# Kernel optimization log

Measured on AMD Instinct MI355X. Metric: run time of the kernel, lower is better.

Reference implementation:

```python
import math
import jax
import jax.numpy as jnp
from jax import lax
import numpy as np

D_MODEL = 1024
BATCH = 4
SEQ = 8192
DEPTH = 2

HEAD_DIM = 64
SB_HEADS = 4
MOBA_HEADS = 4
NSA_HEADS = 8
NSA_KV_GROUPS = 2
NSA_HPG = NSA_HEADS // NSA_KV_GROUPS
N_BRANCHES = 3
SB_WIDTH = SB_HEADS * HEAD_DIM
MOBA_WIDTH = MOBA_HEADS * HEAD_DIM
NSA_WIDTH = NSA_HEADS * HEAD_DIM
NSA_KV_WIDTH = NSA_KV_GROUPS * HEAD_DIM
N_IN = 3 * SB_WIDTH + 3 * MOBA_WIDTH + NSA_WIDTH + 6 * NSA_KV_WIDTH + N_BRANCHES * NSA_HEADS + N_BRANCHES * D_MODEL

SB_Q_BLOCK = 128
SPARSE_Q_BLOCK = 64
MOBA_BLOCK = 256
MOBA_TOPK = 3
CMP_BLOCK = 32
CMP_STRIDE = 16
CMP_HIDDEN = 4 * HEAD_DIM
SLC_BLOCK = 64
SLC_TOPN = 16
WINDOW = 512
N_BUCKETS = 32
REL_MAX_DISTANCE = 128
N_BIAS_HEADS = MOBA_HEADS + NSA_HEADS
D_FF = -(-8 * D_MODEL // (3 * 256)) * 256
NORM_EPS = 1e-6
NEG = -1e30
BIG = 1e30
TINY = 1e-30


def rms_norm(x, g):
    xf = x.astype(jnp.float32)
    y = xf * lax.rsqrt(jnp.mean(xf * xf, axis=-1, keepdims=True) + NORM_EPS)
    return (y * g.astype(jnp.float32)).astype(x.dtype)


def masked_softmax(logits, mask):
    l = jnp.where(mask, logits.astype(jnp.float32), NEG)
    p = jnp.where(mask, jnp.exp(l - jnp.max(l, axis=-1, keepdims=True)), 0.0)
    return p / jnp.maximum(jnp.sum(p, axis=-1, keepdims=True), TINY)


def t5_bucket(dist):
    n = jnp.maximum(dist, 0)
    max_exact = N_BUCKETS // 2
    nf = jnp.maximum(n, 1).astype(jnp.float32)
    large = max_exact + (jnp.log(nf / max_exact) / math.log(REL_MAX_DISTANCE / max_exact) * (N_BUCKETS - max_exact)).astype(jnp.int32)
    large = jnp.minimum(large, N_BUCKETS - 1)
    return jnp.where(n < max_exact, n, large)


def to_heads(t, n_heads):
    b, s, _ = t.shape
    return t.reshape(b, s, n_heads, HEAD_DIM).transpose(0, 2, 1, 3)


def from_heads(t):
    b, h, s, d = t.shape
    return t.transpose(0, 2, 1, 3).reshape(b, s, h * d)


def stick_breaking_attention(q, k, v):
    s_len = q.shape[2]
    scale = HEAD_DIM ** -0.5
    outs = []
    for blk in range(s_len // SB_Q_BLOCK):
        q0 = blk * SB_Q_BLOCK
        kl = q0 + SB_Q_BLOCK
        z = jnp.einsum('bhqd,bhkd->bhqk', q[:, :, q0:kl], k[:, :, :kl]).astype(jnp.float32) * scale
        causal = jnp.arange(kl)[None, :] < (q0 + jnp.arange(SB_Q_BLOCK))[:, None]
        log_stay = jnp.where(causal, jax.nn.log_sigmoid(-z), 0.0)
        log_after = lax.cumsum(log_stay, axis=3, reverse=True) - log_stay
        a = jnp.where(causal, jnp.exp(jax.nn.log_sigmoid(z) + log_after), 0.0)
        outs.append(jnp.einsum('bhqk,bhkd->bhqd', a.astype(v.dtype), v[:, :, :kl]))
    return jnp.concatenate(outs, axis=2)


def moba_attention(q, k, v, tbl):
    b, h, s_len, d = q.shape
    qb = SPARSE_Q_BLOCK
    nblk = -(-s_len // MOBA_BLOCK)
    pad = nblk * MOBA_BLOCK - s_len
    kp = jnp.pad(k, ((0, 0), (0, 0), (0, pad), (0, 0)))
    vp = jnp.pad(v, ((0, 0), (0, 0), (0, pad), (0, 0)))
    kb = kp.reshape(b, h, nblk, MOBA_BLOCK, d)
    vb = vp.reshape(b, h, nblk, MOBA_BLOCK, d)
    kmean = jnp.mean(kb.astype(jnp.float32), axis=3).astype(k.dtype)
    topk = min(MOBA_TOPK, nblk)
    scale = HEAD_DIM ** -0.5
    bi = jnp.arange(b)[:, None, None, None]
    hi = jnp.arange(h)[None, :, None, None]
    hb = jnp.arange(h)[None, :, None, None, None]
    in_blk = jnp.arange(MOBA_BLOCK)
    blk_ids = jnp.arange(nblk)

    def chunk(c):
        q0 = c * qb
        tpos = q0 + jnp.arange(qb)
        cur = q0 // MOBA_BLOCK
        qc = lax.dynamic_slice_in_dim(q, q0, qb, axis=2)
        score = jnp.einsum('bhqd,bhnd->bhqn', qc, kmean).astype(jnp.float32)
        score = jnp.where(blk_ids < cur, score, NEG)
        _, idx = lax.top_k(score, topk)
        k_sel = kb[bi, hi, idx]
        v_sel = vb[bi, hi, idx]
        pos_sel = idx[..., None] * MOBA_BLOCK + in_blk
        l_sel = jnp.einsum('bhqd,bhqnkd->bhqnk', qc, k_sel).astype(jnp.float32) * scale
        l_sel = l_sel + tbl[hb, t5_bucket(tpos[:, None, None] - pos_sel)]
        own0 = cur * MOBA_BLOCK
        k_own = lax.dynamic_slice_in_dim(kp, own0, MOBA_BLOCK, axis=2)
        v_own = lax.dynamic_slice_in_dim(vp, own0, MOBA_BLOCK, axis=2)
        dist_own = tpos[:, None] - (own0 + in_blk)[None, :]
        l_own = jnp.einsum('bhqd,bhkd->bhqk', qc, k_own).astype(jnp.float32) * scale + tbl[:, t5_bucket(dist_own)]
        m_sel = jnp.broadcast_to((jnp.arange(topk) < cur)[:, None], (topk, MOBA_BLOCK)).reshape(topk * MOBA_BLOCK)
        mask = jnp.concatenate([jnp.broadcast_to(m_sel, (qb, topk * MOBA_BLOCK)), dist_own >= 0], axis=-1)
        logits = jnp.concatenate([l_sel.reshape(b, h, qb, topk * MOBA_BLOCK), l_own], axis=-1)
        p = masked_softmax(logits, mask)
        p_sel = p[..., :topk * MOBA_BLOCK].reshape(b, h, qb, topk, MOBA_BLOCK).astype(v.dtype)
        p_own = p[..., topk * MOBA_BLOCK:].astype(v.dtype)
        return jnp.einsum('bhqnk,bhqnkd->bhqd', p_sel, v_sel) + jnp.einsum('bhqk,bhkd->bhqd', p_own, v_own)

    o = lax.map(chunk, jnp.arange(s_len // qb))
    return o.transpose(1, 2, 0, 3, 4).reshape(b, h, s_len, d)


def nsa_compress(t, pos, w1, w2):
    b, g, s_len, d = t.shape
    n_cmp = (s_len - CMP_BLOCK) // CMP_STRIDE + 1
    idx = np.arange(n_cmp)[:, None] * CMP_STRIDE + np.arange(CMP_BLOCK)[None, :]
    blocks = (t[:, :, idx] + pos).reshape(b, g, n_cmp, CMP_BLOCK * d)
    return jax.nn.gelu(blocks @ w1) @ w2


def nsa_attention(q, k_cmp, v_cmp, k_slc, v_slc, k_win, v_win, gates, k_cmp_norm, cmp_pos, cmp_w1, cmp_w2, tbl):
    b, g, hpg, s_len, d = q.shape
    qb = SPARSE_Q_BLOCK
    scale = HEAD_DIM ** -0.5
    n_cmp = (s_len - CMP_BLOCK) // CMP_STRIDE + 1
    cmp_start = np.arange(n_cmp) * CMP_STRIDE
    cmp_end = jnp.asarray(cmp_start + CMP_BLOCK - 1)
    kc = rms_norm(nsa_compress(k_cmp, cmp_pos[0], cmp_w1[0], cmp_w2[0]), k_cmp_norm)
    vc = nsa_compress(v_cmp, cmp_pos[1], cmp_w1[1], cmp_w2[1])
    n_slc = s_len // SLC_BLOCK
    slc_start = np.arange(n_slc) * SLC_BLOCK
    overlap = jnp.asarray(((cmp_start[:, None] < slc_start[None, :] + SLC_BLOCK)
                           & (cmp_start[:, None] + CMP_BLOCK > slc_start[None, :])).astype(np.float32))
    n_sel = min(SLC_TOPN, n_slc)
    ks_blk = k_slc.reshape(b, g, n_slc, SLC_BLOCK, d)
    vs_blk = v_slc.reshape(b, g, n_slc, SLC_BLOCK, d)
    kw_pad = jnp.pad(k_win, ((0, 0), (0, 0), (WINDOW, 0), (0, 0)))
    vw_pad = jnp.pad(v_win, ((0, 0), (0, 0), (WINDOW, 0), (0, 0)))
    bi = jnp.arange(b)[:, None, None, None]
    gi = jnp.arange(g)[None, :, None, None]
    gb = jnp.arange(g)[None, :, None, None, None, None]
    hb = jnp.arange(hpg)[None, None, :, None, None, None]
    blk_ids = jnp.arange(n_slc)
    in_blk = jnp.arange(SLC_BLOCK)
    win_off = jnp.arange(qb + WINDOW)

    def chunk(c):
        q0 = c * qb
        tpos = q0 + jnp.arange(qb)
        qc = lax.dynamic_slice_in_dim(q, q0, qb, axis=3)
        dist_c = tpos[:, None] - cmp_end[None, :]
        l_c = jnp.einsum('bghqd,bgnd->bghqn', qc, kc).astype(jnp.float32) * scale + tbl[:, :, t5_bucket(dist_c)]
        p_c = masked_softmax(l_c, dist_c >= 0)
        o_c = jnp.einsum('bghqn,bgnd->bghqd', p_c.astype(vc.dtype), vc)
        imp = jnp.einsum('bghqn,nm->bgqm', p_c, overlap)
        cur = tpos // SLC_BLOCK
        forced = (blk_ids == 0) | (blk_ids == cur[:, None]) | (blk_ids == cur[:, None] - 1)
        score = jnp.where(forced, BIG, imp)
        score = jnp.where(blk_ids <= cur[:, None], score, NEG)
        _, sidx = lax.top_k(score, n_sel)
        k_sel = ks_blk[bi, gi, sidx]
        v_sel = vs_blk[bi, gi, sidx]
        dist_s = tpos[:, None, None] - (sidx[..., None] * SLC_BLOCK + in_blk)
        l_s = jnp.einsum('bghqd,bgqnkd->bghqnk', qc, k_sel).astype(jnp.float32) * scale
        l_s = l_s + tbl[gb, hb, t5_bucket(dist_s)[:, :, None]]
        p_s = masked_softmax(l_s.reshape(b, g, hpg, qb, n_sel * SLC_BLOCK),
                             (dist_s >= 0).reshape(b, g, 1, qb, n_sel * SLC_BLOCK))
        o_s = jnp.einsum('bghqnk,bgqnkd->bghqd', p_s.reshape(b, g, hpg, qb, n_sel, SLC_BLOCK).astype(v_sel.dtype), v_sel)
        kwin = lax.dynamic_slice_in_dim(kw_pad, q0, qb + WINDOW, axis=2)
        vwin = lax.dynamic_slice_in_dim(vw_pad, q0, qb + WINDOW, axis=2)
        pos_w = q0 - WINDOW + win_off
        dist_w = tpos[:, None] - pos_w[None, :]
        m_w = (dist_w >= 0) & (dist_w < WINDOW) & (pos_w >= 0)[None, :]
        l_w = jnp.einsum('bghqd,bgkd->bghqk', qc, kwin).astype(jnp.float32) * scale + tbl[:, :, t5_bucket(dist_w)]
        p_w = masked_softmax(l_w, m_w)
        o_w = jnp.einsum('bghqk,bgkd->bghqd', p_w.astype(vwin.dtype), vwin)
        return o_c, o_s, o_w

    o_c, o_s, o_w = lax.map(chunk, jnp.arange(s_len // qb))

    def unchunk(o):
        return o.transpose(1, 2, 3, 0, 4, 5).reshape(b, g, hpg, s_len, d)

    return gates[0] * unchunk(o_c) + gates[1] * unchunk(o_s) + gates[2] * unchunk(o_w)


def split_points():
    widths = [SB_WIDTH] * 3 + [MOBA_WIDTH] * 3 + [NSA_WIDTH] + [NSA_KV_WIDTH] * 6 + [N_BRANCHES * NSA_HEADS, N_BRANCHES * D_MODEL]
    return [int(p) for p in np.cumsum(widths)[:-1]]


def hybrid_layer(x, rel_bias, attn_norm, w_in, moba_q_norm, moba_k_norm, nsa_q_norm, nsa_k_norm,
                 nsa_cmp_pos, nsa_cmp_w1, nsa_cmp_w2, w_branch, w_out, ffn_norm, w_gate_up, w_down):
    b, s_len, _ = x.shape
    h = rms_norm(x, attn_norm)
    (sb_q, sb_k, sb_v, mb_q, mb_k, mb_v, ns_q, ns_kc, ns_vc, ns_ks, ns_vs, ns_kw, ns_vw,
     ns_gate, br_gate) = jnp.split(h @ w_in, split_points(), axis=-1)
    tbl = rel_bias.T
    o_a = from_heads(stick_breaking_attention(to_heads(sb_q, SB_HEADS), to_heads(sb_k, SB_HEADS), to_heads(sb_v, SB_HEADS)))
    o_b = from_heads(moba_attention(rms_norm(to_heads(mb_q, MOBA_HEADS), moba_q_norm),
# ... rest of the reference not shown
```

## Files before the change

### kernel.hip

```cpp
#include <hip/hip_runtime.h>
#include <hip/hip_cooperative_groups.h>
#include <cstdio>
#include <cstdint>
namespace cg = cooperative_groups;
namespace pg8 {
#define PG8_LAS __attribute__((address_space(3)))
typedef unsigned short bf16_t;
typedef short bf16x8 __attribute__((ext_vector_type(8)));
typedef float f32x4 __attribute__((ext_vector_type(4)));
typedef unsigned u32x4 __attribute__((ext_vector_type(4)));
constexpr int BM = 256, BK = 64, HALF = 128, HTB = HALF * BK * 2  , STAGE_BYTES = 8 * HTB, NXCD = 8, WGM = 8;

__host__ __device__ __forceinline__ int lds_byte(int r, int c) { const int st = (r >> 4) * 2 + (c >> 5), rr = r & 15, cc = c & 31, ob = rr * 64 + cc * 2; return st * 1024 + (ob ^ (((ob >> 9) & 1) << 5)); }
__host__ __device__ __forceinline__ void stage_rc(int b, int& R, int& C) { const int st = b / 1024, sb = b % 1024, swz = sb ^ (((sb >> 9) & 1) << 5); R = (st >> 1) * 16 + swz / 64; C = (st & 1) * 32 + (swz % 64) / 2; }
__host__ __device__ __forceinline__ int perm32(int rho) { const int n = rho >> 4, i = rho & 15; return 8 * (i >> 2) + 4 * n + (i & 3); }

struct Unit { int pm, pn; };
struct Gemm { const bf16_t* A; const bf16_t* Bt; int M, N, K, lda, ldb; };

struct StaticOrder {
    int nM, nN, nwg, G, c;
    __host__ __device__ void init(int M, int N, int G_, int c_) { nM = M / BM; nN = N / BM; nwg = nM * nN; G = G_; c = c_; }
    __host__ __device__ bool next(int i, Unit& u) const {
        const long L = (long)i * G + c; if (L >= nwg) return false;
// ... 157 lines not shown
__device__ __forceinline__ float wave_sum(float v) { v += __shfl_xor(v, 1); v += __shfl_xor(v, 2); v += __shfl_xor(v, 4); v += __shfl_xor(v, 8); v += __shfl_xor(v, 16); v += __shfl_xor(v, 32); return v; }
__device__ __forceinline__ float wave_max(float v) { v = fmaxf(v, __shfl_xor(v, 1)); v = fmaxf(v, __shfl_xor(v, 2)); v = fmaxf(v, __shfl_xor(v, 4)); v = fmaxf(v, __shfl_xor(v, 8)); v = fmaxf(v, __shfl_xor(v, 16)); v = fmaxf(v, __shfl_xor(v, 32)); return v; }
__device__ __forceinline__ float sigmoidf_(float x) { return __builtin_amdgcn_rcpf(1.0f + __expf(-x)); }
__device__ __forceinline__ float ex2(float x) { return __builtin_amdgcn_exp2f(x); }
__device__ __forceinline__ float lg2(float x) { return __builtin_amdgcn_logf(x); }

template <int MAP> __device__ __forceinline__ int mapcol(int p) {
    const int pn = p >> 8, q = p & 255, bj = q >> 7, wc = (q >> 5) & 3, n = (q >> 4) & 1, fq = (q >> 2) & 3, e = q & 3;
    const int lc = 64 * wc + 32 * bj + 8 * fq + 4 * n + e;
    if (MAP == 3) return p;
    if (MAP == 0) return 256 * pn + lc;
    if (MAP == 1) { if (pn <= 10) return 256 * pn + lc; if (pn == 11) return lc < 24 ? 2816 + lc : -1; return 2840 + 256 * (pn - 12) + lc; }
    const int j = 128 * pn + 32 * wc + 8 * fq + 4 * n + e; return bj ? DFF + j : j;
}

struct EpiRes {
    static constexpr bool PERM = false, AFTER_DRAIN = false;
    const float* res; float* out;
    __device__ __forceinline__ void operator()(const f32x4 (&acc)[2][2][4][2], const pg8::Unit& u, int wr, int wc, int fr_, int fq_) const {
        int fr = fr_, fq = fq_; asm volatile("" : "+v"(fr), "+v"(fq));
#pragma unroll
        for (int ai = 0; ai < 2; ++ai)
#pragma unroll
            for (int m = 0; m < 4; ++m) { const unsigned row = (unsigned)(u.pm * 256 + 128 * ai + 64 * wr + 16 * m + fr);
#pragma unroll
                for (int bj = 0; bj < 2; ++bj)
#pragma unroll
                    for (int n = 0; n < 2; ++n) { const unsigned o = row * 1024u + (unsigned)(u.pn * 256 + 64 * wc + 32 * bj + 8 * fq + 4 * n);
                        const f32x4 r = *(const f32x4*)(res + o); *(f32x4*)(out + o) = r + acc[ai][bj][m][n]; }
                __builtin_amdgcn_sched_barrier(0); }
    }
};
struct EpiResNormB {
    static constexpr bool PERM = false, AFTER_DRAIN = false;
    const float* res; bf16_t* xb; float* ssq;
    __device__ __forceinline__ void operator()(const f32x4 (&acc)[2][2][4][2], const pg8::Unit& u, int wr, int wc, int fr_, int fq_) const {
        int fr = fr_, fq = fq_; asm volatile("" : "+v"(fr), "+v"(fq));
#pragma unroll
        for (int ai = 0; ai < 2; ++ai)
#pragma unroll
            for (int m = 0; m < 4; ++m) { const unsigned row = (unsigned)(u.pm * 256 + 128 * ai + 64 * wr + 16 * m + fr); float ss = 0.f;
#pragma unroll
                for (int bj = 0; bj < 2; ++bj) { const unsigned o = row * 1024u + (unsigned)(u.pn * 256 + 64 * wc + 32 * bj + 8 * fq);
                    const f32x4 r0 = *(const f32x4*)(res + o), r1 = *(const f32x4*)(res + o + 4);
                    const f32x4 x0 = r0 + acc[ai][bj][m][0], x1 = r1 + acc[ai][bj][m][1];
                    u32x4 w; w.x = pk2(x0[0], x0[1]); w.y = pk2(x0[2], x0[3]); w.z = pk2(x1[0], x1[1]); w.w = pk2(x1[2], x1[3]);
                    *(u32x4*)(xb + o) = w;
                    ss += (x0[0] * x0[0] + x0[1] * x0[1]) + (x0[2] * x0[2] + x0[3] * x0[3]) + (x1[0] * x1[0] + x1[1] * x1[1]) + (x1[2] * x1[2] + x1[3] * x1[3]); }
                ss += __shfl_xor(ss, 16); ss += __shfl_xor(ss, 32);
                if (fq == 0) atomicAdd(ssq + row, ss);
                __builtin_amdgcn_sched_barrier(0); }
    }
};
struct EpiResB {
    static constexpr bool PERM = false, AFTER_DRAIN = false;
    const bf16_t* resb; float* out;
    __device__ __forceinline__ void operator()(const f32x4 (&acc)[2][2][4][2], const pg8::Unit& u, int wr, int wc, int fr_, int fq_) const {
        int fr = fr_, fq = fq_; asm volatile("" : "+v"(fr), "+v"(fq));
#pragma unroll
        for (int ai = 0; ai < 2; ++ai)
#pragma unroll
            for (int m = 0; m < 4; ++m) { const unsigned row = (unsigned)(u.pm * 256 + 128 * ai + 64 * wr + 16 * m + fr);
#pragma unroll
                for (int bj = 0; bj < 2; ++bj) { const unsigned o = row * 1024u + (unsigned)(u.pn * 256 + 64 * wc + 32 * bj + 8 * fq);
                    const u32x4 rb = *(const u32x4*)(resb + o); const f32x4 a0 = acc[ai][bj][m][0], a1 = acc[ai][bj][m][1];
                    f32x4 y0, y1; y0[0] = bflo(rb.x) + a0[0]; y0[1] = bfhi(rb.x) + a0[1]; y0[2] = bflo(rb.y) + a0[2]; y0[3] = bfhi(rb.y) + a0[3];
                    y1[0] = bflo(rb.z) + a1[0]; y1[1] = bfhi(rb.z) + a1[1]; y1[2] = bflo(rb.w) + a1[2]; y1[3] = bfhi(rb.w) + a1[3];
                    *(f32x4*)(out + o) = y0; *(f32x4*)(out + o + 4) = y1; }
                __builtin_amdgcn_sched_barrier(0); }
    }
};
struct EpiSwiglu {
    static constexpr bool PERM = false, AFTER_DRAIN = false;
    bf16_t* act; const float* ssq;
    __device__ __forceinline__ void operator()(const f32x4 (&acc)[2][2][4][2], const pg8::Unit& u, int wr, int wc, int fr_, int fq_) const {
        int fr = fr_, fq = fq_; asm volatile("" : "+v"(fr), "+v"(fq));
#pragma unroll
        for (int ai = 0; ai < 2; ++ai)
#pragma unroll
            for (int m = 0; m < 4; ++m) { const unsigned row = (unsigned)(u.pm * 256 + 128 * ai + 64 * wr + 16 * m + fr);
                float v[8]; const float rs = __builtin_amdgcn_rsqf(ssq[row] * (1.0f / DM) + 1e-6f);
#pragma unroll
                for (int n = 0; n < 2; ++n)
#pragma unroll
                    for (int e = 0; e < 4; ++e) { const float g = acc[ai][0][m][n][e] * rs, up = acc[ai][1][m][n][e] * rs; v[4 * n + e] = g * sigmoidf_(g) * up; }
                u32x4 w; w.x = pk2(v[0], v[1]); w.y = pk2(v[2], v[3]); w.z = pk2(v[4], v[5]); w.w = pk2(v[6], v[7]);
                *(u32x4*)(act + (row * 2816u + (unsigned)(u.pn * 128 + 32 * wc + 8 * fq))) = w; }
    }
};
template <int MODE> struct EpiBranch {
    static constexpr bool PERM = false, AFTER_DRAIN = false;
    const bf16_t* brg; bf16_t* mix; int s;
    __device__ __forceinline__ void operator()(const f32x4 (&acc)[2][2][4][2], const pg8::Unit& u, int wr, int wc, int fr_, int fq_) const {
        int fr = fr_, fq = fq_; asm volatile("" : "+v"(fr), "+v"(fq));
#pragma unroll
        for (int ai = 0; ai < 2; ++ai)
#pragma unroll
            for (int m = 0; m < 4; ++m) { const unsigned row = (unsigned)(u.pm * 256 + 128 * ai + 64 * wr + 16 * m + fr);
#pragma unroll
                for (int bj = 0; bj < 2; ++bj)
#pragma unroll
                    for (int n = 0; n < 2; ++n) { const unsigned c = (unsigned)(u.pn * 256 + 64 * wc + 32 * bj + 8 * fq + 4 * n);
                        const u32x2 g = *(const u32x2*)(brg + (row * 3072u + 1024u * (unsigned)s + c));
                        u32x2 o = {0u, 0u}; if (MODE) o = *(const u32x2*)(mix + (row * 1024u + c));
                        const f32x4 a = acc[ai][bj][m][n];
                        u32x2 w;
                        w.x = pk2(bflo(o.x) + bflo(g.x) * a[0], bfhi(o.x) + bfhi(g.x) * a[1]);
                        w.y = pk2(bflo(o.y) + bflo(g.y) * a[2], bfhi(o.y) + bfhi(g.y) * a[3]);
                        *(u32x2*)(mix + (row * 1024u + c)) = w; }
                __builtin_amdgcn_sched_barrier(0); }
    }
};
struct EpiCmp1 {
    static constexpr bool PERM = false, AFTER_DRAIN = false;
    const float* bias; float* hid;
    __device__ __forceinline__ void operator()(const f32x4 (&acc)[2][2][4][2], const pg8::Unit& u, int wr, int wc, int fr_, int fq_) const {
        int fr = fr_, fq = fq_; asm volatile("" : "+v"(fr), "+v"(fq));
#pragma unroll
        for (int ai = 0; ai < 2; ++ai)
#pragma unroll
            for (int m = 0; m < 4; ++m) { const unsigned row = (unsigned)(u.pm * 256 + 128 * ai + 64 * wr + 16 * m + fr);
#pragma unroll
                for (int bj = 0; bj < 2; ++bj)
#pragma unroll
                    for (int n = 0; n < 2; ++n) { const int c = 64 * wc + 32 * bj + 8 * fq + 4 * n;
                        const f32x4 b = *(const f32x4*)(bias + c); f32x4 x = acc[ai][bj][m][n] + b, y;
#pragma unroll
                        for (int e = 0; e < 4; ++e) { const float t = x[e], z = 0.7978845608028654f * (t + 0.044715f * t * t * t);
                            const float th = 1.0f - 2.0f * __builtin_amdgcn_rcpf(1.0f + __expf(2.0f * z)); y[e] = 0.5f * t * (1.0f + th); }
                        *(f32x4*)(hid + (row * 256u + (unsigned)c)) = y; } }
    }
};
struct EpiStoreF32 {
    static constexpr bool PERM = false, AFTER_DRAIN = false;
    float* hid;
    __device__ __forceinline__ void operator()(const f32x4 (&acc)[2][2][4][2], const pg8::Unit& u, int wr, int wc, int fr_, int fq_) const {
        int fr = fr_, fq = fq_; asm volatile("" : "+v"(fr), "+v"(fq));
#pragma unroll
        for (int ai = 0; ai < 2; ++ai)
#pragma unroll
            for (int m = 0; m < 4; ++m) { const unsigned row = (unsigned)(u.pm * 256 + 128 * ai + 64 * wr + 16 * m + fr);
#pragma unroll
                for (int bj = 0; bj < 2; ++bj)
#pragma unroll
                    for (int n = 0; n < 2; ++n) *(f32x4*)(hid + (row * 256u + (unsigned)(64 * wc + 32 * bj + 8 * fq + 4 * n))) = acc[ai][bj][m][n]; }
    }
};
__device__ __forceinline__ unsigned gq8(float x) { return (unsigned)(sigmoidf_(x) * 255.0f + 0.5f); }
struct EpiInproj {
    static constexpr bool PERM = false, AFTER_DRAIN = false;
    unsigned char* wsb; const float* nwb;
    __device__ __forceinline__ void operator()(const f32x4 (&acc)[2][2][4][2], const pg8::Unit& u, int wr, int wc, int fr_, int fq_) const {
        int fr = fr_, fq = fq_; asm volatile("" : "+v"(fr), "+v"(fq));
        const int t = u.pn; unsigned char* hb = wsb + WS_B; float* nsg = (float*)(wsb + WS_NSG); bf16_t* brg = (bf16_t*)(wsb + WS_A);
        const float* mqn = nwb; const float* mkn = nwb + 64; const float* nqn = nwb + 128; const float* nkn = nwb + 192;
        if (t <= 10) {
            const int hd = 4 * t + wc;
            const int grp = hd < 24 ? (hd >> 2) : (hd < 32 ? 6 : 7 + ((hd - 32) >> 1));
            const int hh = hd < 24 ? (hd & 3) : (hd < 32 ? hd - 24 : (hd & 1));
            const int H = grp < 6 ? 4 : (grp == 6 ? 8 : 2);
            bf16_t* base = (bf16_t*)(hb + (grp <= 6 ? (size_t)16 * grp : (size_t)(128 + 8 * (grp - 7))) * MiB);
            const bool trans = (grp == 2) | (grp == 5) | (grp == 10) | (grp == 12);
            const bool norm = (grp == 3) | (grp == 4) | (grp == 6) | (grp == 9) | (grp == 11);
            const float qs = ((grp == 0) | (grp == 3) | (grp == 6)) ? 0.125f * L2E : 1.0f;
            const float* nw = grp == 3 ? mqn : (grp == 4 ? mkn : (grp == 6 ? nqn : (grp == 9 ? nkn + 64 : nkn + 128)));
#pragma unroll
            for (int ai = 0; ai < 2; ++ai)
#pragma unroll
                for (int m = 0; m < 4; ++m) { const int row = u.pm * 256 + 128 * ai + 64 * wr + 16 * m + fr; const int b = row >> 13, s = row & 8191;
                    float v[2][8];
#pragma unroll
                    for (int bj = 0; bj < 2; ++bj)
#pragma unroll
                        for (int n = 0; n < 2; ++n)
#pragma unroll
                            for (int e = 0; e < 4; ++e) v[bj][4 * n + e] = acc[ai][bj][m][n][e];
                    float sc = qs;
                    if (norm) { float ss = 0.f;
#pragma unroll
                        for (int bj = 0; bj < 2; ++bj)
#pragma unroll
                            for (int j = 0; j < 8; ++j) ss += v[bj][j] * v[bj][j];
                        ss += __shfl_xor(ss, 16); ss += __shfl_xor(ss, 32);
                        sc = qs * __builtin_amdgcn_rsqf(ss * (1.0f / 64.0f) + 1e-6f);
#pragma unroll
                        for (int bj = 0; bj < 2; ++bj) { const f32x4 w0 = *(const f32x4*)(nw + 32 * bj + 8 * fq), w1 = *(const f32x4*)(nw + 32 * bj + 8 * fq + 4);
#pragma unroll
                            for (int e = 0; e < 4; ++e) { v[bj][e] *= w0[e]; v[bj][4 + e] *= w1[e]; } } }
                    if (!trans) {
#pragma unroll
                        for (int bj = 0; bj < 2; ++bj) { u32x4 w; w.x = pk2(v[bj][0] * sc, v[bj][1] * sc); w.y = pk2(v[bj][2] * sc, v[bj][3] * sc); w.z = pk2(v[bj][4] * sc, v[bj][5] * sc); w.w = pk2(v[bj][6] * sc, v[bj][7] * sc);
                            *(u32x4*)(base + (unsigned)(((b * H + hh) * SEQ + s) * 64 + 32 * bj + 8 * fq)) = w; }
                    } else {
#pragma unroll
                        for (int bj = 0; bj < 2; ++bj)
#pragma unroll
                            for (int j = 0; j < 8; j += 2) { const unsigned w = pk2(v[bj][j], v[bj][j + 1]); bf16_t* d = base + (unsigned)(((b * H + hh) * 64 + 32 * bj + 8 * fq + j) * SEQ + s);
                                d[0] = (bf16_t)(w & 0xffffu); d[SEQ] = (bf16_t)(w >> 16); }
                    } }
        } else if (t == 11) {
            if (wc == 0 && fq < 3) {
#pragma unroll
                for (int ai = 0; ai < 2; ++ai)
#pragma unroll
                    for (int m = 0; m < 4; ++m) { const unsigned row = (unsigned)(u.pm * 256 + 128 * ai + 64 * wr + 16 * m + fr);
#pragma unroll
                        for (int n = 0; n < 2; ++n) { f32x4 y;
#pragma unroll
                            for (int e = 0; e < 4; ++e) y[e] = sigmoidf_(acc[ai][0][m][n][e]);
                            *(f32x4*)(nsg + (row * 24u + (unsigned)(8 * fq + 4 * n))) = y; } }
            }
        } else {
#pragma unroll
            for (int ai = 0; ai < 2; ++ai)
#pragma unroll
                for (int m = 0; m < 4; ++m) { const unsigned row = (unsigned)(u.pm * 256 + 128 * ai + 64 * wr + 16 * m + fr);
#pragma unroll
                    for (int bj = 0; bj < 2; ++bj) { const f32x4 a0 = acc[ai][bj][m][0], a1 = acc[ai][bj][m][1]; u32x2 w;
                        w.x = gq8(a0[0]) | (gq8(a0[1]) << 8) | (gq8(a0[2]) << 16) | (gq8(a0[3]) << 24);
                        w.y = gq8(a1[0]) | (gq8(a1[1]) << 8) | (gq8(a1[2]) << 16) | (gq8(a1[3]) << 24);
                        *(u32x2*)((unsigned char*)brg + (row * 3072u + (unsigned)((t - 12) * 256 + 64 * wc + 32 * bj + 8 * fq))) = w; } }
        }
    }
};

template <int MAP> __device__ __forceinline__ void prep_w(const float* __restrict__ W, int K, int ldw, bf16_t* __restrict__ Bt, int Np, int ldb, LAS unsigned char* lds, int tid, int bx, int G, const float* kscale = nullptr) {
    const int ntp = Np >> 6, ntiles = ntp * (K >> 6), w = tid >> 6, lane = tid & 63;
    float v[8];
    int tile = bx;
    if (tile < ntiles) { const int tk = tile / ntp, tp = tile - tk * ntp; const int col = mapcol<MAP>(tp * 64 + lane); const float* s = W + (size_t)(tk * 64 + 8 * w) * ldw + (col < 0 ? 0 : col);
#pragma unroll
        for (int i = 0; i < 8; ++i) v[i] = col >= 0 ? s[(size_t)i * ldw] * (kscale ? kscale[tk * 64 + 8 * w + i] : 1.0f) : 0.f; }
    for (; tile < ntiles; tile += G) {
        const int tk = tile / ntp, tp = tile - tk * ntp;
        u32x4 pw; pw.x = pk2(v[0], v[1]); pw.y = pk2(v[2], v[3]); pw.z = pk2(v[4], v[5]); pw.w = pk2(v[6], v[7]);
        *(LAS u32x4*)(lds + lane * 144 + w * 16) = pw;
        __syncthreads();
        const int nx = tile + G;
        if (nx < ntiles) { const int tk2 = nx / ntp, tp2 = nx - tk2 * ntp; const int col = mapcol<MAP>(tp2 * 64 + lane); const float* s = W + (size_t)(tk2 * 64 + 8 * w) * ldw + (col < 0 ? 0 : col);
#pragma unroll
            for (int i = 0; i < 8; ++i) v[i] = col >= 0 ? s[(size_t)i * ldw] * (kscale ? kscale[tk2 * 64 + 8 * w + i] : 1.0f) : 0.f; }
        { const int p = tid >> 3, pc = tid & 7; const u32x4 o = *(LAS const u32x4*)(lds + p * 144 + pc * 16);
            *(u32x4*)(Bt + (size_t)(tp * 64 + p) * ldb + tk * 64 + pc * 8) = o; }
        __syncthreads();
    }
}
__device__ __forceinline__ void rmsnorm_rows(const float* __restrict__ x, const float* __restrict__ g, bf16_t* __restrict__ h, int gwave, int nwaves, int lane) {
    for (int row = gwave; row < MTOK; row += nwaves) {
        const f32x4* xr = (const f32x4*)(x + (size_t)row * DM); f32x4 v[4]; float ss = 0.f;
#pragma unroll
        for (int i = 0; i < 4; ++i) { v[i] = xr[lane + 64 * i]; ss += v[i][0] * v[i][0] + v[i][1] * v[i][1] + v[i][2] * v[i][2] + v[i][3] * v[i][3]; }
        ss = wave_sum(ss); const float rs = __builtin_amdgcn_rsqf(ss * (1.0f / DM) + 1e-6f);
#pragma unroll
        for (int i = 0; i < 4; ++i) { const f32x4 gv = ((const f32x4*)g)[lane + 64 * i]; u32x2 w; w.x = pk2(v[i][0] * rs * gv[0], v[i][1] * rs * gv[1]); w.y = pk2(v[i][2] * rs * gv[2], v[i][3] * rs * gv[3]);
            *(u32x2*)(h + (size_t)row * DM + (lane + 64 * i) * 4) = w; }
    }
}

#define MFMA32(a, b, c) __builtin_amdgcn_mfma_f32_32x32x16_bf16((a), (b), (c), 0, 0, 0)
__device__ __forceinline__ void stage_ld(const bf16_t* K, const bf16_t* Vt, int ldvt, int key0, int tid, u32x4& rk, u32x4& rv) {
    const int row = tid >> 3, pc = tid & 7;
    rk = *(const u32x4*)(K + (size_t)(key0 + row) * 64 + pc * 8);
    rv = *(const u32x4*)(Vt + (size_t)row * ldvt + key0 + pc * 8);
}
__device__ __forceinline__ void stage_st(LAS unsigned char* lds, int buf, int tid, const u32x4& rk, const u32x4& rv) {
    const int row = tid >> 3, pc = tid & 7; LAS unsigned char* p = lds + buf * 18432 + row * 144 + pc * 16;
    *(LAS u32x4*)p = rk; *(LAS u32x4*)(p + 9216) = rv;
}
__device__ __forceinline__ void load_q(const bf16_t* qrow, int h, bf16x8 (&qf)[4]) {
#pragma unroll
    for (int kk = 0; kk < 4; ++kk) qf[kk] = *(const bf16x8*)(qrow + 16 * kk + 8 * h);
// ... 392 lines not shown
#define FG_GATE(src, rt_, ct_) { *(LAS u32x4*)(patch + (lane >> 1) * 48 + (lane & 1) * 16) = src; }
#define FG_ACC(rt_, ct_) { float gg[16]; \
            _Pragma("unroll") for (int i = 0; i < 16; ++i) { const int tr = 8 * (i >> 2) + 4 * h + (i & 3); gg[i] = (float)(*(LAS const unsigned char*)(patch + tr * 48 + r)) * (1.0f / 255.0f); } \
            _Pragma("unroll") for (int p2 = 0; p2 < 8; ++p2) { const unsigned tv = tot[rt_][ct_][p2]; \
                tot[rt_][ct_][p2] = pk2(fmaf(gg[2 * p2], seg[rt_][ct_][2 * p2], bflo(tv)), fmaf(gg[2 * p2 + 1], seg[rt_][ct_][2 * p2 + 1], bfhi(tv))); seg[rt_][ct_][2 * p2] = 0.f; seg[rt_][ct_][2 * p2 + 1] = 0.f; } }
        if (segend) { FG_GLD(g0, 0, 0); FG_GLD(g1, 0, 1); }
        FG_COMPUTE(1);
        if (segend) {
            FG_GATE(g0, 0, 0); FG_GLD(g0, 1, 0); FG_ACC(0, 0);
            FG_GATE(g1, 0, 1); FG_GLD(g1, 1, 1); FG_ACC(0, 1);
            FG_GATE(g0, 1, 0); FG_ACC(1, 0);
            FG_GATE(g1, 1, 1); FG_ACC(1, 1);
        }
#undef FG_GLD
#undef FG_GATE
#undef FG_ACC
        fg_st(lds, tid, ra0, rb0);
        FG_BAR();
    }
#undef FG_COMPUTE
#undef FG_BAR
#pragma unroll
    for (int rt = 0; rt < 2; ++rt)
#pragma unroll
        for (int ct = 0; ct < 2; ++ct) { const int tok0 = pm * 256 + 64 * wr + 32 * rt, n0 = pn * 128 + 64 * wc + 32 * ct;
#pragma unroll
            for (int p2 = 0; p2 < 8; ++p2) { const int tr = 8 * (p2 >> 1) + 4 * h + 2 * (p2 & 1); const unsigned tv = tot[rt][ct][p2];
                *(LAS unsigned short*)(patch + tr * 80 + r * 2) = (unsigned short)(tv & 0xffffu); *(LAS unsigned short*)(patch + (tr + 1) * 80 + r * 2) = (unsigned short)(tv >> 16); }
#pragma unroll
            for (int j = 0; j < 2; ++j) { const int p = lane + 64 * j; const u32x4 ov = *(LAS const u32x4*)(patch + (p >> 2) * 80 + (p & 3) * 16);
                *(u32x4*)(mix + ((unsigned)(tok0 + (p >> 2)) * 1024u + (unsigned)(n0 + 8 * (p & 3)))) = ov; } }
}

#define LAUNDER_S(x) asm volatile("" : "+s"(x))
#define GAS __attribute__((address_space(1)))
#define INP(k) ({ int k_ = (k); LAUNDER_S(k_); (const float*)(const GAS float*)P.in[k_]; })
#define POUT ((float*)(GAS float*)P.out)
#define PHASE_BEGIN int L = layer; LAUNDER_S(L); GAS unsigned char* wsg_ = (GAS unsigned char*)P.ws; LAUNDER_S(wsg_); unsigned char* ws = (unsigned char*)wsg_; int G = gridDim.x, bx = blockIdx.x; LAUNDER_S(G); LAUNDER_S(bx); int tid = threadIdx.x; asm volatile("" : "+v"(tid)); const int lane = tid & 63, wave = __builtin_amdgcn_readfirstlane(tid >> 6); (void)lane; (void)wave; (void)G; (void)bx; (void)L; (void)ws;
__global__ void __launch_bounds__(512, 2) hybrid_fwd(Params P) {
    extern __shared__ __attribute__((aligned(16))) unsigned char lds_raw[];
    LAS unsigned char* lds = (LAS unsigned char*)lds_raw;
    cg::grid_group grid = cg::this_grid();
#pragma unroll 1
    for (int layer = 0; layer < 2; ++layer) {
#ifndef REP_A
#define REP_A 1
#endif
#ifndef REP_CD
#define REP_CD 1
#endif
        for (int repa_ = 0; repa_ < REP_A; ++repa_)
        { PHASE_BEGIN
            const int gtid = bx * 512 + tid, gthreads = G * 512, gwave = bx * 8 + wave, nwaves = G * 8;
            prep_w<1>(INP(3) + (size_t)L * DM * NIN, DM, NIN, (bf16_t*)(ws + WS_WIN), NINP, DM, lds, tid, bx, G);
            prep_w<3>(INP(11) + (size_t)L * DM * DM, DM, DM, (bf16_t*)(ws + WS_WBR), DM, DM, lds, tid, bx, G);
            prep_w<0>(INP(12) + (size_t)L * DM * DM, DM, DM, (bf16_t*)(ws + WS_WOUT), DM, DM, lds, tid, bx, G);
            prep_w<2>(INP(14) + (size_t)L * DM * 2 * DFF, DM, 2 * DFF, (bf16_t*)(ws + WS_WGU), 2 * DFF, DM, lds, tid, bx, G, INP(13) + L * DM);
            for (int i = gtid; i < MTOK; i += gthreads) ((float*)(ws + WS_SMALL + 262144))[i] = 0.f;
            prep_w<0>(INP(15) + (size_t)L * DFF * DM, DFF, DM, (bf16_t*)(ws + WS_WDN), DM, DFF, lds, tid, bx, G);
            const float* cw1 = INP(9) + (size_t)L * 2 * 2048 * 256;
            prep_w<0>(cw1, 2048, 256, (bf16_t*)(ws + WS_WC1), 256, 2048, lds, tid, bx, G);
            prep_w<0>(cw1 + 2048 * 256, 2048, 256, (bf16_t*)(ws + WS_WC1) + 256 * 2048, 256, 2048, lds, tid, bx, G);
            rmsnorm_rows(L == 0 ? INP(0) : (const float*)POUT, INP(2) + L * DM, (bf16_t*)(ws + WS_H), gwave, nwaves, lane);
            if (gwave < 512) { const int kv = gwave >> 8, j = gwave & 255; const float* pp = INP(8) + (size_t)L * 2 * 2048 + kv * 2048; const float* ww = cw1 + (size_t)kv * 2048 * 256 + j; float a = 0.f;
#pragma unroll 8
                for (int i = lane; i < 2048; i += 64) a = fmaf(pp[i], ww[(size_t)i * 256], a);
                a = wave_sum(a);
                if (lane == 0) ((float*)(ws + WS_SMALL))[kv * 256 + j] = a; }
            if (bx == 1 && tid < 384) { float* nw = (float*)(ws + WS_SMALL + 2048); const float v = tid < 64 ? (INP(4) + L * 64)[tid] : (tid < 128 ? (INP(5) + L * 64)[tid - 64] : (tid < 192 ? (INP(6) + L * 64)[tid - 128] : (INP(7) + L * 192)[tid - 192])); nw[tid] = v; }
        }
        grid.sync();

        { PHASE_BEGIN
            pg8::Gemm g{(const bf16_t*)(ws + WS_H), (const bf16_t*)(ws + WS_WIN), MTOK, NINP, DM, DM, DM}; pg8::StaticOrder S; S.init(MTOK, NINP, G, bx);
            EpiInproj E{ws, (const float*)(ws + WS_SMALL + 2048)};
#ifndef SKIP_B
            pg8::gemm_phase<EpiInproj, pg8::StaticOrder, true, true>(lds, g, S, E, tid);
#endif
        }
        grid.sync();

        for (int repcd_ = 0; repcd_ < REP_CD; ++repcd_) {
        { PHASE_BEGIN
            if (bx < 128) { const int kv = bx >> 6, ks = (bx >> 4) & 3;
                pg8::Gemm g{(const bf16_t*)(ws + WS_B + (kv ? HB_VCR : HB_KCR) * MiB) + ks * 512, (const bf16_t*)(ws + WS_WC1) + (size_t)kv * 256 * 2048 + ks * 512, 4096, 256, 512, 1024, 2048};
                pg8::StaticOrder S; S.init(4096, 256, G, bx & 15);
                EpiStoreF32 E{(float*)(ws + WS_H) + (size_t)(kv * 4 + ks) * 4096 * 256};
#ifndef SKIP_C
                pg8::gemm_phase<EpiStoreF32, pg8::StaticOrder, true, true>(lds, g, S, E, tid);
#endif
            } else {
                const bf16_t* mbk = (const bf16_t*)(ws + WS_B + HB_MBK * MiB); float* KMEAN = (float*)(ws + WS_SMALL + 4096);
                for (int item = (bx - 128) * 8 + wave; item < 512; item += (G - 128) * 8) { const int bh = item >> 5, n = item & 31;
                    const bf16_t* kp = mbk + ((size_t)bh * SEQ + 256 * n) * 64 + lane; float a = 0.f;
#pragma unroll 8
                    for (int j = 0; j < 256; ++j) a += bf2f(kp[(size_t)j * 64]);
                    KMEAN[(size_t)item * 64 + lane] = a * (1.0f / 256.0f); }
            }
        }
        grid.sync();

        { PHASE_BEGIN
            const int gwave = bx * 8 + wave, nwaves = G * 8;
            const float* cw2 = INP(10) + (size_t)L * 2 * 256 * 64; const float* nkn = INP(7) + L * 192;
            bf16_t* KC = (bf16_t*)(ws + WS_KC); bf16_t* VCT = (bf16_t*)(ws + WS_VCT);
            for (int row = gwave; row < 8192; row += nwaves) { const int kv = row >> 12, rr = row & 4095, bg = rr >> 9, n = rr & 511;
                f32x4 hv = *(const f32x4*)((const float*)(ws + WS_SMALL) + kv * 256 + 4 * lane);
                { const float* pp = (const float*)(ws + WS_H) + ((size_t)(kv * 4) * 4096 + rr) * 256 + 4 * lane;
#pragma unroll
                    for (int ks = 0; ks < 4; ++ks) hv += *(const f32x4*)(pp + (size_t)ks * 4096 * 256);
#pragma unroll
                    for (int e = 0; e < 4; ++e) { const float t = hv[e], z = 0.7978845608028654f * (t + 0.044715f * t * t * t);
                        const float th = 1.0f - 2.0f * __builtin_amdgcn_rcpf(1.0f + __expf(2.0f * z)); hv[e] = 0.5f * t * (1.0f + th); } }
                const float* wp = cw2 + (size_t)kv * 256 * 64 + lane; float a = 0.f;
#pragma unroll
                for (int k = 0; k < 256; ++k) { const float hk = __uint_as_float(__builtin_amdgcn_readlane(__float_as_uint(hv[k & 3]), k >> 2)); a = fmaf(hk, wp[k * 64], a); }
                if (kv == 0) { const float ss = wave_sum(a * a); float y = a * __builtin_amdgcn_rsqf(ss * (1.0f / 64.0f) + 1e-6f) * nkn[lane]; if (n == 511) y = 0.f;
                    KC[((size_t)bg * 512 + n) * 64 + lane] = (bf16_t)(pk2(y, 0.f) & 0xffffu); }
                else { if (n == 511) a = 0.f; VCT[((size_t)bg * 64 + lane) * 512 + n] = (bf16_t)(pk2(a, 0.f) & 0xffffu); } }
        }
        grid.sync();

        }
        { PHASE_BEGIN
            LAS unsigned* misc = (LAS unsigned*)(lds + ATT_MISC); LAS float* btab = (LAS float*)(lds + ATT_BT);
            const float* rel_bias = INP(1);
            __syncthreads();
            if (wave == 0) { const float* mqn = INP(4) + L * 64; const float* mkn = INP(5) + L * 64; const float* nqn = INP(6) + L * 64; const float* nkn = INP(7) + L * 192;
// ... 3 lines not shown
                for (int i = 0; i < 6; ++i) bm = fmaxf(bm, fabsf(rel_bias[lane + 64 * i]));
                gq = wave_max(gq); gk = wave_max(gk); bm = wave_max(bm);
                if (lane == 0) ((LAS float*)misc)[2] = 8.0f * gq * gk + bm; }
            __syncthreads();
            const float shift = ((LAS float*)misc)[2];
            for (int i = tid; i < 12 * BT_N; i += 512) { const int hd = i / BT_N, jx = i - hd * BT_N; const int d = jx - 64;
                float v = -3.0e38f;
                if (d >= 0) { int bk; if (d < 16) bk = d; else if (d >= 128) bk = 31; else { bk = 16 + (int)(__log2f((float)d * (1.0f / 16.0f)) * (16.0f / 3.0f)); bk = bk > 31 ? 31 : bk; }
                    v = (rel_bias[bk * 12 + hd] - shift) * L2E; }
                btab[i] = v; }
            __syncthreads();
#ifndef REP_E
#define REP_E 1
#endif
            for (int rep_ = 0; rep_ < REP_E; ++rep_) {
            unsigned* ctl = (unsigned*)(ws + WS_CTL) + L + 2 * rep_;
            unsigned char* HBUF = ws + WS_B; bf16_t* OMIX = (bf16_t*)(ws + WS_H);
            for (;;) {
                __syncthreads();
                if (tid == 0) misc[0] = atomicAdd(ctl, 1u);
                __syncthreads();
                const int u = (int)misc[0];
                if (u >= 2048) break;
                int tidu = tid; asm volatile("" : "+v"(tidu));
                if (u < 1024) { const int c = 127 - (u >> 3), bg = u & 7;
#ifndef SKIP_NSA
                    nsa_unit(lds, HBUF, (const bf16_t*)(ws + WS_KC), (const bf16_t*)(ws + WS_VCT), (const float*)(ws + WS_NSG), OMIX, bg >> 1, bg & 1, c, tidu);
#endif
                }
                else if (u < 1536) { const int v = u - 1024;
#ifndef SKIP_MOBA
                    moba_unit(lds, HBUF, (const float*)(ws + WS_SMALL + 4096), OMIX, (v & 15) >> 2, v & 3, 31 - (v >> 4), tidu);
#endif
                }
                else { const int v = u - 1536;
#ifndef SKIP_SB
                    sb_unit(lds, HBUF, OMIX, (v & 15) >> 2, v & 3, 31 - (v >> 4), tidu);
#endif
                }
            }
            }
        }
        grid.sync();

        { PHASE_BEGIN
            for (int it = bx; it < 256; it += G)
                for (int i = 0; i < 4; ++i) { int tidu = tid; asm volatile("" : "+v"(tidu));
                    branch_tile(lds, (const bf16_t*)(ws + WS_H), (const bf16_t*)(ws + WS_WBR), (const bf16_t*)(ws + WS_A), (bf16_t*)(ws + WS_B), it >> 1, 4 * (it & 1) + i, tidu); }
        }
        grid.sync();

        { PHASE_BEGIN
            pg8::Gemm g{(const bf16_t*)(ws + WS_B), (const bf16_t*)(ws + WS_WOUT), MTOK, DM, DM, DM, DM}; pg8::StaticOrder S; S.init(MTOK, DM, G, bx);
            EpiResNormB E{L == 0 ? INP(0) : (const float*)POUT, (bf16_t*)(ws + WS_H), (float*)(ws + WS_SMALL + 262144)};
#ifndef SKIP_GJ
            pg8::gemm_phase<EpiResNormB, pg8::StaticOrder, true, true>(lds, g, S, E, tid);
#endif
        }
        grid.sync();

        { PHASE_BEGIN
            pg8::Gemm g{(const bf16_t*)(ws + WS_H), (const bf16_t*)(ws + WS_WGU), MTOK, 2 * DFF, DM, DM, DM}; pg8::StaticOrder S; S.init(MTOK, 2 * DFF, G, bx); EpiSwiglu E{(bf16_t*)(ws + WS_A), (const float*)(ws + WS_SMALL + 262144)};
#ifndef SKIP_I
            pg8::gemm_phase<EpiSwiglu, pg8::StaticOrder, true, true>(lds, g, S, E, tid);
#endif
        }
        grid.sync();

        { PHASE_BEGIN
            pg8::Gemm g{(const bf16_t*)(ws + WS_A), (const bf16_t*)(ws + WS_WDN), MTOK, DM, DFF, DFF, DFF}; pg8::StaticOrder S; S.init(MTOK, DM, G, bx); EpiResB E{(const bf16_t*)(ws + WS_H), POUT};
#ifndef SKIP_GJ
            pg8::gemm_phase<EpiResB, pg8::StaticOrder, true, true>(lds, g, S, E, tid);
#endif
        }
        if (layer == 0) grid.sync();
    }
}

extern "C" void kernel_launch(void* const* d_in, const int* in_sizes, int n_in, void* d_out, int out_size, void* d_ws, size_t ws_size, hipStream_t stream) {
    static int grid = 0;
    if (grid == 0) {
        if (n_in != 16 || out_size != MTOK * DM || ws_size < WS_END) { fprintf(stderr, "kernel_launch: unexpected shapes (n_in %d out %d ws %zu, need ws >= %zu)\n", n_in, out_size, ws_size, (size_t)WS_END); grid = -1; return; }
        int dev = 0, cus = 0, per_cu = 0;
        hipGetDevice(&dev); hipDeviceGetAttribute(&cus, hipDeviceAttributeMultiprocessorCount, dev);
        if (hipFuncSetAttribute((const void*)hybrid_fwd, hipFuncAttributeMaxDynamicSharedMemorySize, LDS_BYTES) != hipSuccess) { fprintf(stderr, "kernel_launch: hipFuncSetAttribute failed\n"); grid = -1; return; }
        if (hipOccupancyMaxActiveBlocksPerMultiprocessor(&per_cu, (const void*)hybrid_fwd, 512, LDS_BYTES) != hipSuccess || per_cu < 1) { fprintf(stderr, "kernel_launch: occupancy query gave %d\n", per_cu); per_cu = 1; }
        (void)hipGetLastError();
        grid = cus * 1;
    }
    if (grid < 0) return;
    hipMemsetAsync((char*)d_ws + WS_CTL, 0, 4096, stream);
    Params p{};
    for (int i = 0; i < 16; ++i) p.in[i] = (const float*)d_in[i];
    p.out = (float*)d_out; p.ws = (unsigned char*)d_ws;
    void* args[] = {&p};
    hipError_t e = hipLaunchCooperativeKernel((const void*)hybrid_fwd, dim3(grid), dim3(512), args, LDS_BYTES, stream);
    if (e != hipSuccess) fprintf(stderr, "cooperative launch failed: %s (grid %d)\n", hipGetErrorString(e), grid);
}
```

Measured before the change: 4.499 ms.

## Fuse layer-1 attention RMSNorm into layer-0 down-proj epilogue and in-proj scaling

Result: no change. 4.462 ms (-0.8%).

```diff
diff --git a/kernel.hip b/kernel.hip
--- a/kernel.hip
+++ b/kernel.hip
@@ -233,6 +233,28 @@
                 __builtin_amdgcn_sched_barrier(0); }
     }
 };
+struct EpiResNormBB {
+    static constexpr bool PERM = false, AFTER_DRAIN = false;
+    const bf16_t* resb; bf16_t* xb; float* ssq;
+    __device__ __forceinline__ void operator()(const f32x4 (&acc)[2][2][4][2], const pg8::Unit& u, int wr, int wc, int fr_, int fq_) const {
+        int fr = fr_, fq = fq_; asm volatile("" : "+v"(fr), "+v"(fq));
+#pragma unroll
+        for (int ai = 0; ai < 2; ++ai)
+#pragma unroll
+            for (int m = 0; m < 4; ++m) { const unsigned row = (unsigned)(u.pm * 256 + 128 * ai + 64 * wr + 16 * m + fr); float ss = 0.f;
+#pragma unroll
+                for (int bj = 0; bj < 2; ++bj) { const unsigned o = row * 1024u + (unsigned)(u.pn * 256 + 64 * wc + 32 * bj + 8 * fq);
+                    const u32x4 rb = *(const u32x4*)(resb + o); const f32x4 a0 = acc[ai][bj][m][0], a1 = acc[ai][bj][m][1];
+                    const float y0 = bflo(rb.x) + a0[0], y1 = bfhi(rb.x) + a0[1], y2 = bflo(rb.y) + a0[2], y3 = bfhi(rb.y) + a0[3];
+                    const float y4 = bflo(rb.z) + a1[0], y5 = bfhi(rb.z) + a1[1], y6 = bflo(rb.w) + a1[2], y7 = bfhi(rb.w) + a1[3];
+                    u32x4 w; w.x = pk2(y0, y1); w.y = pk2(y2, y3); w.z = pk2(y4, y5); w.w = pk2(y6, y7);
+                    *(u32x4*)(xb + o) = w;
+                    ss += (y0 * y0 + y1 * y1) + (y2 * y2 + y3 * y3) + (y4 * y4 + y5 * y5) + (y6 * y6 + y7 * y7); }
+                ss += __shfl_xor(ss, 16); ss += __shfl_xor(ss, 32);
+                if (fq == 0) atomicAdd(ssq + row, ss);
+                __builtin_amdgcn_sched_barrier(0); }
+    }
+};
 struct EpiResB {
     static constexpr bool PERM = false, AFTER_DRAIN = false;
     const bf16_t* resb; float* out;
@@ -330,7 +352,7 @@
 __device__ __forceinline__ unsigned gq8(float x) { return (unsigned)(sigmoidf_(x) * 255.0f + 0.5f); }
 struct EpiInproj {
     static constexpr bool PERM = false, AFTER_DRAIN = false;
-    unsigned char* wsb; const float* nwb;
+    unsigned char* wsb; const float* nwb; const float* rsq;
     __device__ __forceinline__ void operator()(const f32x4 (&acc)[2][2][4][2], const pg8::Unit& u, int wr, int wc, int fr_, int fq_) const {
         int fr = fr_, fq = fq_; asm volatile("" : "+v"(fr), "+v"(fq));
         const int t = u.pn; unsigned char* hb = wsb + WS_B; float* nsg = (float*)(wsb + WS_NSG); bf16_t* brg = (bf16_t*)(wsb + WS_A);
@@ -349,13 +371,14 @@
             for (int ai = 0; ai < 2; ++ai)
 #pragma unroll
                 for (int m = 0; m < 4; ++m) { const int row = u.pm * 256 + 128 * ai + 64 * wr + 16 * m + fr; const int b = row >> 13, s = row & 8191;
+                    const float rin = rsq ? __builtin_amdgcn_rsqf(rsq[row] * (1.0f / DM) + 1e-6f) : 1.0f;
                     float v[2][8];
 #pragma unroll
                     for (int bj = 0; bj < 2; ++bj)
 #pragma unroll
                         for (int n = 0; n < 2; ++n)
 #pragma unroll
-                            for (int e = 0; e < 4; ++e) v[bj][4 * n + e] = acc[ai][bj][m][n][e];
+                            for (int e = 0; e < 4; ++e) v[bj][4 * n + e] = acc[ai][bj][m][n][e] * rin;
                     float sc = qs;
                     if (norm) { float ss = 0.f;
 #pragma unroll
@@ -385,10 +408,11 @@
                 for (int ai = 0; ai < 2; ++ai)
 #pragma unroll
                     for (int m = 0; m < 4; ++m) { const unsigned row = (unsigned)(u.pm * 256 + 128 * ai + 64 * wr + 16 * m + fr);
+                        const float rin = rsq ? __builtin_amdgcn_rsqf(rsq[row] * (1.0f / DM) + 1e-6f) : 1.0f;
 #pragma unroll
                         for (int n = 0; n < 2; ++n) { f32x4 y;
 #pragma unroll
-                            for (int e = 0; e < 4; ++e) y[e] = sigmoidf_(acc[ai][0][m][n][e]);
+                            for (int e = 0; e < 4; ++e) y[e] = sigmoidf_(acc[ai][0][m][n][e] * rin);
                             *(f32x4*)(nsg + (row * 24u + (unsigned)(8 * fq + 4 * n))) = y; } }
             }
         } else {
@@ -396,8 +420,9 @@
             for (int ai = 0; ai < 2; ++ai)
 #pragma unroll
                 for (int m = 0; m < 4; ++m) { const unsigned row = (unsigned)(u.pm * 256 + 128 * ai + 64 * wr + 16 * m + fr);
-#pragma unroll
-                    for (int bj = 0; bj < 2; ++bj) { const f32x4 a0 = acc[ai][bj][m][0], a1 = acc[ai][bj][m][1]; u32x2 w;
+                    const float rin = rsq ? __builtin_amdgcn_rsqf(rsq[row] * (1.0f / DM) + 1e-6f) : 1.0f;
+#pragma unroll
+                    for (int bj = 0; bj < 2; ++bj) { const f32x4 a0 = acc[ai][bj][m][0] * rin, a1 = acc[ai][bj][m][1] * rin; u32x2 w;
                         w.x = gq8(a0[0]) | (gq8(a0[1]) << 8) | (gq8(a0[2]) << 16) | (gq8(a0[3]) << 24);
                         w.y = gq8(a1[0]) | (gq8(a1[1]) << 8) | (gq8(a1[2]) << 16) | (gq8(a1[3]) << 24);
                         *(u32x2*)((unsigned char*)brg + (row * 3072u + (unsigned)((t - 12) * 256 + 64 * wc + 32 * bj + 8 * fq))) = w; } }
@@ -896,16 +921,16 @@
         for (int repa_ = 0; repa_ < REP_A; ++repa_)
         { PHASE_BEGIN
             const int gtid = bx * 512 + tid, gthreads = G * 512, gwave = bx * 8 + wave, nwaves = G * 8;
-            prep_w<1>(INP(3) + (size_t)L * DM * NIN, DM, NIN, (bf16_t*)(ws + WS_WIN), NINP, DM, lds, tid, bx, G);
+            prep_w<1>(INP(3) + (size_t)L * DM * NIN, DM, NIN, (bf16_t*)(ws + WS_WIN), NINP, DM, lds, tid, bx, G, L == 0 ? (const float*)nullptr : INP(2) + L * DM);
             prep_w<3>(INP(11) + (size_t)L * DM * DM, DM, DM, (bf16_t*)(ws + WS_WBR), DM, DM, lds, tid, bx, G);
             prep_w<0>(INP(12) + (size_t)L * DM * DM, DM, DM, (bf16_t*)(ws + WS_WOUT), DM, DM, lds, tid, bx, G);
             prep_w<2>(INP(14) + (size_t)L * DM * 2 * DFF, DM, 2 * DFF, (bf16_t*)(ws + WS_WGU), 2 * DFF, DM, lds, tid, bx, G, INP(13) + L * DM);
-            for (int i = gtid; i < MTOK; i += gthreads) ((float*)(ws + WS_SMALL + 262144))[i] = 0.f;
+            for (int i = gtid; i < MTOK; i += gthreads) { ((float*)(ws + WS_SMALL + 262144))[i] = 0.f; if (L == 0) ((float*)(ws + WS_SMALL + 393216))[i] = 0.f; }
             prep_w<0>(INP(15) + (size_t)L * DFF * DM, DFF, DM, (bf16_t*)(ws + WS_WDN), DM, DFF, lds, tid, bx, G);
             const float* cw1 = INP(9) + (size_t)L * 2 * 2048 * 256;
             prep_w<0>(cw1, 2048, 256, (bf16_t*)(ws + WS_WC1), 256, 2048, lds, tid, bx, G);
             prep_w<0>(cw1 + 2048 * 256, 2048, 256, (bf16_t*)(ws + WS_WC1) + 256 * 2048, 256, 2048, lds, tid, bx, G);
-            rmsnorm_rows(L == 0 ? INP(0) : (const float*)POUT, INP(2) + L * DM, (bf16_t*)(ws + WS_H), gwave, nwaves, lane);
+            if (L == 0) rmsnorm_rows(INP(0), INP(2), (bf16_t*)(ws + WS_H), gwave, nwaves, lane);
             if (gwave < 512) { const int kv = gwave >> 8, j = gwave & 255; const float* pp = INP(8) + (size_t)L * 2 * 2048 + kv * 2048; const float* ww = cw1 + (size_t)kv * 2048 * 256 + j; float a = 0.f;
 #pragma unroll 8
                 for (int i = lane; i < 2048; i += 64) a = fmaf(pp[i], ww[(size_t)i * 256], a);
@@ -916,8 +941,8 @@
         grid.sync();
 
         { PHASE_BEGIN
-            pg8::Gemm g{(const bf16_t*)(ws + WS_H), (const bf16_t*)(ws + WS_WIN), MTOK, NINP, DM, DM, DM}; pg8::StaticOrder S; S.init(MTOK, NINP, G, bx);
-            EpiInproj E{ws, (const float*)(ws + WS_SMALL + 2048)};
+            pg8::Gemm g{L == 0 ? (const bf16_t*)(ws + WS_H) : (const bf16_t*)POUT, (const bf16_t*)(ws + WS_WIN), MTOK, NINP, DM, DM, DM}; pg8::StaticOrder S; S.init(MTOK, NINP, G, bx);
+            EpiInproj E{ws, (const float*)(ws + WS_SMALL + 2048), L == 0 ? (const float*)nullptr : (const float*)(ws + WS_SMALL + 393216)};
 #ifndef SKIP_B
             pg8::gemm_phase<EpiInproj, pg8::StaticOrder, true, true>(lds, g, S, E, tid);
 #endif
@@ -1027,10 +1052,10 @@
 
         { PHASE_BEGIN
             pg8::Gemm g{(const bf16_t*)(ws + WS_B), (const bf16_t*)(ws + WS_WOUT), MTOK, DM, DM, DM, DM}; pg8::StaticOrder S; S.init(MTOK, DM, G, bx);
-            EpiResNormB E{L == 0 ? INP(0) : (const float*)POUT, (bf16_t*)(ws + WS_H), (float*)(ws + WS_SMALL + 262144)};
-#ifndef SKIP_GJ
-            pg8::gemm_phase<EpiResNormB, pg8::StaticOrder, true, true>(lds, g, S, E, tid);
-#endif
+            if (L == 0) { EpiResNormB E{INP(0), (bf16_t*)(ws + WS_H), (float*)(ws + WS_SMALL + 262144)};
+                pg8::gemm_phase<EpiResNormB, pg8::StaticOrder, true, true>(lds, g, S, E, tid); }
+            else { EpiResNormBB E{(const bf16_t*)POUT, (bf16_t*)(ws + WS_H), (float*)(ws + WS_SMALL + 262144)};
+                pg8::gemm_phase<EpiResNormBB, pg8::StaticOrder, true, true>(lds, g, S, E, tid); }
         }
         grid.sync();
 
@@ -1043,10 +1068,10 @@
         grid.sync();
 
         { PHASE_BEGIN
-            pg8::Gemm g{(const bf16_t*)(ws + WS_A), (const bf16_t*)(ws + WS_WDN), MTOK, DM, DFF, DFF, DFF}; pg8::StaticOrder S; S.init(MTOK, DM, G, bx); EpiResB E{(const bf16_t*)(ws + WS_H), POUT};
-#ifndef SKIP_GJ
-            pg8::gemm_phase<EpiResB, pg8::StaticOrder, true, true>(lds, g, S, E, tid);
-#endif
+            pg8::Gemm g{(const bf16_t*)(ws + WS_A), (const bf16_t*)(ws + WS_WDN), MTOK, DM, DFF, DFF, DFF}; pg8::StaticOrder S; S.init(MTOK, DM, G, bx); if (L == 0) { EpiResNormBB E{(const bf16_t*)(ws + WS_H), (bf16_t*)POUT, (float*)(ws + WS_SMALL + 393216)};
+                pg8::gemm_phase<EpiResNormBB, pg8::StaticOrder, true, true>(lds, g, S, E, tid); }
+            else { EpiResB E{(const bf16_t*)(ws + WS_H), POUT};
+                pg8::gemm_phase<EpiResB, pg8::StaticOrder, true, true>(lds, g, S, E, tid); }
         }
         if (layer == 0) grid.sync();
     }
```
